# Performance work log

Hardware: AMD Instinct MI355X
Metric: run time of the kernel (lower is better)

Reference implementation:

```python
"""Hybrid parallel-branch DiT-style backbone over latent tokens with a shared-trunk context prefix.

Each of DEPTH layers (same weights for context and latent tokens):
  adaLN(shift,scale,gate) from SiLU(c) (latent) or SiLU(c_ctx) (context)
  RMSNorm -> modulate -> ONE combined input projection whose columns feed three parallel mixers:
     A: FNet Fourier mixing (real part of 2-D DFT over positions x group channels, 4 groups of 128)
     B: short gated conv  B * dwconv3(C * xbar)
     C: differential attention (8 heads, 2-D axial rotary on latent tokens; latent queries see
        context keys + all latent keys in one softmax, context queries see context keys only)
  each branch -> its own projection to D_MODEL, merged by per-channel sigmoid gates (from the
  same projection), ONE output projection, gated residual add
  RMSNorm -> modulate -> gated MLP with centred depthwise width-3 conv before the activation,
  gated residual add
final RMSNorm on the latent stream.

Inputs: x (BATCH, SEQ, D_MODEL), c (BATCH, D_MODEL), ctx (BATCH, CTX_LEN, D_MODEL),
c_ctx (D_MODEL,), per-layer weights stacked along a leading DEPTH axis.
Output: (BATCH, SEQ, D_MODEL) latent stream.
"""
import math
import jax, jax.numpy as jnp
from jax import lax
import numpy as np

D_MODEL = 2048
BATCH = 2
SEQ = 4096
DEPTH = 4

GRID_W = 64
CTX_LEN = 256

FOURIER_GROUPS = 4
FOURIER_GROUP_W = D_MODEL // 16
FOURIER_W = FOURIER_GROUPS * FOURIER_GROUP_W
CONV_W = D_MODEL // 4
N_HEADS = 8
HEAD_DIM = D_MODEL // (4 * N_HEADS)
VAL_DIM = 2 * HEAD_DIM
ATTN_QK_W = N_HEADS * 2 * HEAD_DIM
ATTN_V_W = N_HEADS * VAL_DIM
ROPE_THETA = 10000.0
Q_BLOCK = 128
ATTN_SCALE = HEAD_DIM ** -0.5
SUBLN_EPS = 1e-5
N_BRANCH = 3
Q_OFF = FOURIER_W + 3 * CONV_W
K_OFF = Q_OFF + ATTN_QK_W
V_END = K_OFF + ATTN_QK_W + ATTN_V_W
N_IN = V_END + N_BRANCH * D_MODEL
D_FF = ((8 * D_MODEL // 3 + 255) // 256) * 256
EPS = 1e-6


def rmsnorm(x, g, eps=EPS):
    xf = x.astype(jnp.float32)
    y = xf * lax.rsqrt(jnp.mean(xf * xf, axis=-1, keepdims=True) + eps)
    return (y * g.astype(jnp.float32)).astype(x.dtype)


def modulate(x, shift, scale):
    return x * (1.0 + scale) + shift


def dwconv3(x, w):
    xp = jnp.pad(x, ((0, 0), (1, 1), (0, 0)))
    return xp[:, :-2] * w[0] + xp[:, 1:-1] * w[1] + xp[:, 2:] * w[2]


def split_in(p):
    sizes = (FOURIER_W, CONV_W, CONV_W, CONV_W, ATTN_QK_W, ATTN_QK_W, ATTN_V_W,
             D_MODEL, D_MODEL, D_MODEL)
    return jnp.split(p, [int(s) for s in np.cumsum(sizes)[:-1]], axis=-1)


def fourier_mix(u):
    b, l, _ = u.shape
    ug = u.reshape(b, l, FOURIER_GROUPS, FOURIER_GROUP_W).astype(jnp.float32)
    f = jnp.fft.fft2(ug, axes=(1, 3), norm="ortho")
    return jnp.real(f).reshape(b, l, FOURIER_W).astype(u.dtype)


def axial_rope_tables(length):
    rows = length // GRID_W
    row = jnp.repeat(jnp.arange(rows), GRID_W).astype(jnp.float32)
    col = jnp.tile(jnp.arange(GRID_W), rows).astype(jnp.float32)
    n_freq = HEAD_DIM // 4
    inv = ROPE_THETA ** (-(2.0 * jnp.arange(n_freq, dtype=jnp.float32)) / (HEAD_DIM // 2))
    ang = jnp.stack([row[:, None] * inv, col[:, None] * inv], axis=1)
    return jnp.cos(ang), jnp.sin(ang)


def rope2d(x, cos, sin):
    b, l, h, c, d = x.shape
    xr = x.reshape(b, l, h, c, 2, 2, d // 4).astype(jnp.float32)
    x1, x2 = xr[..., 0, :], xr[..., 1, :]
    cs = cos[None, :, None, None]
    sn = sin[None, :, None, None]
    out = jnp.stack([x1 * cs - x2 * sn, x2 * cs + x1 * sn], axis=-2)
    return out.reshape(b, l, h, c, d).astype(x.dtype)


def diff_lambda(lam, lam_init):
    lf = lam.astype(jnp.float32)
    return jnp.exp(jnp.sum(lf[0] * lf[1])) - jnp.exp(jnp.sum(lf[2] * lf[3])) + lam_init


def diff_attend(q, k, v, lam, subln_g, lam_init):
    s = jnp.einsum('bqhcd,bkhcd->bhcqk', q.astype(jnp.float32), k.astype(jnp.float32)) * ATTN_SCALE
    p = jax.nn.softmax(s, axis=-1)
    a = p[:, :, 0] - lam * p[:, :, 1]
    o = jnp.einsum('bhqk,bkhe->bqhe', a, v.astype(jnp.float32))
    o = o * lax.rsqrt(jnp.mean(o * o, axis=-1, keepdims=True) + SUBLN_EPS)
    o = o * subln_g.astype(jnp.float32) * (1.0 - lam_init)
    return o.reshape(o.shape[0], o.shape[1], N_HEADS * VAL_DIM).astype(v.dtype)


def diff_attend_blocks(q, k, v, lam, subln_g, lam_init):
    b, l = q.shape[0], q.shape[1]
    nblk = l // Q_BLOCK
    qb = q.reshape(b, nblk, Q_BLOCK, N_HEADS, 2, HEAD_DIM).transpose(1, 0, 2, 3, 4, 5)
    ob = lax.map(lambda qq: diff_attend(qq, k, v, lam, subln_g, lam_init), qb)
    return ob.transpose(1, 0, 2, 3).reshape(b, l, N_HEADS * VAL_DIM)


def merge_branches(f_in, cb, cc, cx, attn_o, g_f, g_c, g_a, conv_w, w_bf, w_bc, w_ba, w_o):
    y_f = fourier_mix(f_in) @ w_bf
    y_c = (cb * dwconv3(cc * cx, conv_w)) @ w_bc
    y_a = attn_o @ w_ba
    merged = jax.nn.sigmoid(g_f) * y_f + jax.nn.sigmoid(g_c) * y_c + jax.nn.sigmoid(g_a) * y_a
    return merged @ w_o


def conv_ffn(xm, w_up, conv_w, w_down):
    u = dwconv3(xm @ w_up, conv_w)
    a, v = jnp.split(u, 2, axis=-1)
    return (jax.nn.silu(a) * v) @ w_down


def setup_inputs(seed: int = 0) -> dict:
    key = jax.random.key(seed)
    ks = jax.random.split(key, 20)
    f32 = jnp.float32
    nrm = lambda k, shape, s: jax.random.normal(k, shape, f32) * s
    return {
        "x": nrm(ks[0], (BATCH, SEQ, D_MODEL), 1.0),
        "c": nrm(ks[1], (BATCH, D_MODEL), 1.0),
        "ctx": nrm(ks[2], (BATCH, CTX_LEN, D_MODEL), 1.0),
        "c_ctx": nrm(ks[3], (D_MODEL,), 1.0),
        "w_mod": nrm(ks[4], (DEPTH, D_MODEL, 6 * D_MODEL), 0.5 * D_MODEL ** -0.5),
        "b_mod": nrm(ks[5], (DEPTH, 6 * D_MODEL), 0.01),
        "g_norm1": 1.0 + nrm(ks[6], (DEPTH, D_MODEL), 0.02),
        "g_norm2": 1.0 + nrm(ks[7], (DEPTH, D_MODEL), 0.02),
        "w_in": nrm(ks[8], (DEPTH, D_MODEL, N_IN), D_MODEL ** -0.5),
        "conv_mix_w": nrm(ks[9], (DEPTH, 3, CONV_W), 3 ** -0.5),
        "lambdas": nrm(ks[10], (DEPTH, 4, HEAD_DIM), 0.1),
        "subln_g": 1.0 + nrm(ks[11], (DEPTH, VAL_DIM), 0.02),
        "w_br_fourier": nrm(ks[12], (DEPTH, FOURIER_W, D_MODEL), FOURIER_W ** -0.5),
        "w_br_conv": nrm(ks[13], (DEPTH, CONV_W, D_MODEL), CONV_W ** -0.5),
        "w_br_attn": nrm(ks[14], (DEPTH, ATTN_V_W, D_MODEL), ATTN_V_W ** -0.5),
        "w_out": nrm(ks[15], (DEPTH, D_MODEL, D_MODEL), D_MODEL ** -0.5),
        "w_ffn_up": nrm(ks[16], (DEPTH, D_MODEL, 2 * D_FF), D_MODEL ** -0.5),
        "ffn_conv_w": nrm(ks[17], (DEPTH, 3, 2 * D_FF), 3 ** -0.5),
        "w_ffn_down": nrm(ks[18], (DEPTH, D_FF, D_MODEL), D_FF ** -0.5),
        "g_final": 1.0 + nrm(ks[19], (D_MODEL,), 0.02),
    }


def reference(x, c, ctx, c_ctx, w_mod, b_mod, g_norm1, g_norm2, w_in, conv_mix_w, lambdas,
              subln_g, w_br_fourier, w_br_conv, w_br_attn, w_out, w_ffn_up, ffn_conv_w,
              w_ffn_down, g_final):
    b, l, _ = x.shape
    n_ctx = ctx.shape[1]
    cos, sin = axial_rope_tables(l)
    silu_c = jax.nn.silu(c)
    silu_cc = jax.nn.silu(c_ctx)
    h, hc = x, ctx
    for i in range(DEPTH):
        last = i == DEPTH - 1
        lam_init = 0.8 - 0.6 * math.exp(-0.3 * i)
        lam = diff_lambda(lambdas[i], lam_init)
        sh1, sc1, gt1, sh2, sc2, gt2 = jnp.split((silu_c @ w_mod[i] + b_mod[i])[:, None, :], 6, axis=-1)
        shc1, scc1, gtc1, shc2, scc2, gtc2 = jnp.split(silu_cc @ w_mod[i] + b_mod[i], 6, axis=-1)

        xc = modulate(rmsnorm(hc, g_norm1[i]), shc1, scc1)
        if last:
            kc, vc = jnp.split(xc @ w_in[i][:, K_OFF:V_END], [ATTN_QK_W], axis=-1)
        else:
            fc, cbc, ccc, cxc, qc, kc, vc, gfc, gcc, gac = split_in(xc @ w_in[i])
        kc = kc.reshape(b, n_ctx, N_HEADS, 2, HEAD_DIM)
        vc = vc.reshape(b, n_ctx, N_HEADS, VAL_DIM)

        xl = modulate(rmsnorm(h, g_norm1[i]), sh1, sc1)
        fl, cbl, ccl, cxl, ql, kl, vl, gfl, gcl, gal = split_in(xl @ w_in[i])
        ql = rope2d(ql.reshape(b, l, N_HEADS, 2, HEAD_DIM), cos, sin)
        kl = rope2d(kl.reshape(b, l, N_HEADS, 2, HEAD_DIM), cos, sin)
        k_all = jnp.concatenate([kc, kl], axis=1)
        v_all = jnp.concatenate([vc, vl.reshape(b, l, N_HEADS, VAL_DIM)], axis=1)
        ol = diff_attend_blocks(ql, k_all, v_all, lam, subln_g[i], lam_init)
        h = h + gt1 * merge_branches(fl, cbl, ccl, cxl, ol, gfl, gcl, gal, conv_mix_w[i],
                                     w_br_fourier[i], w_br_conv[i], w_br_attn[i], w_out[i])
        h = h + gt2 * conv_ffn(modulate(rmsnorm(h, g_norm2[i]), sh2, sc2),
                               w_ffn_up[i], ffn_conv_w[i], w_ffn_down[i])

        if not last:
            qc = qc.reshape(b, n_ctx, N_HEADS, 2, HEAD_DIM)
            oc = diff_attend(qc, kc, vc, lam, subln_g[i], lam_init)
            hc = hc + gtc1 * merge_branches(fc, cbc, ccc, cxc, oc, gfc, gcc, gac, conv_mix_w[i],
                                            w_br_fourier[i], w_br_conv[i], w_br_attn[i], w_out[i])
            hc = hc + gtc2 * conv_ffn(modulate(rmsnorm(hc, g_norm2[i]), shc2, scc2),
                                      w_ffn_up[i], ffn_conv_w[i], w_ffn_down[i])
    return rmsnorm(h, g_final)
```

## Files before the change

kernel.hip:

```cpp
#include <hip/hip_runtime.h>
#include <cstdio>
#include <cstdint>

#ifndef MK_ONE_LAUNCH
#define MK_ONE_LAUNCH 1
#endif
#ifndef MK_SIMPLE_GEMM
#define MK_SIMPLE_GEMM 0
#endif
#ifndef MK_FUSE_ACT
#define MK_FUSE_ACT (!MK_SIMPLE_GEMM)
#endif
#ifndef MK_FFT
#define MK_FFT (!MK_SIMPLE_GEMM)
#endif
#ifndef PROBE_STEP
#define PROBE_STEP (-1)
#endif
#ifndef PROBE_REP
#define PROBE_REP 1
#endif
#ifndef MK_SIMPLE_ATTN
#define MK_SIMPLE_ATTN 0
#endif
// ... 694 lines not shown
__device__ __forceinline__ void norm_mod_phase(const Params& p, const Ctx& F0, int layer, int which) {
    const Ctx F = fresh(F0);
    const bf16* h = (const bf16*)(p.ws + WS_H); bf16* xn = (bf16*)(p.ws + WS_XN);
    const float* g = p.in[which == 0 ? I_G1 : I_G2] + (size_t)layer * DM;
    const float* modl = (const float*)(p.ws + WS_MOD) + (size_t)layer * 3 * NMOD;
    const int shoff = which == 0 ? 0 : 3 * DM, scoff = shoff + DM;
    LAS float* tab = (LAS float*)F.lds;
    for (int u = F.vcu; u < 256; u += F.G) {
        __syncthreads();
        { const int c4 = 4 * F.tid, li = (F.tid & 1) * 1024 + 4 * (F.tid >> 1);
          const f32x4 gg = *(const f32x4*)(g + c4);
#pragma unroll
          for (int s2 = 0; s2 < 2; ++s2) { const float* md = modl + (size_t)(s2 == 0 ? (u >> 7) : 2) * NMOD;
              const f32x4 sc = *(const f32x4*)(md + scoff + c4), sh = *(const f32x4*)(md + shoff + c4);
              *(LAS f32x4*)(tab + s2 * 4096 + li) = gg * (1.0f + sc); *(LAS f32x4*)(tab + s2 * 4096 + 2048 + li) = sh; } }
        __syncthreads();
        const int row0 = 32 * u + 4 * F.wave;
        if (layer == 0 && which == 0) {
            for (int r = 0; r < 4; ++r) norm_row_f32(p.in[I_X] + (size_t)(row0 + r) * DM, xn + (size_t)(row0 + r) * DM, tab, F.lane);
            if (F.wave < 2) norm_row_f32(p.in[I_CTX] + (size_t)(2 * u + F.wave) * DM, xn + (size_t)(ML + 2 * u + F.wave) * DM, tab + 4096, F.lane);
        } else {
            norm_rows_bf16<4>(h, xn, tab, row0, F.lane);
            if (F.wave < 2 && !(which == 1 && layer + 1 == DEPTH)) norm_rows_bf16<1>(h, xn, tab + 4096, ML + 2 * u + F.wave, F.lane);
        }
    }
}
__device__ __forceinline__ void mixer_prep_phase(const Params& p, const Ctx& F0, int layer) {
    const Ctx F = fresh(F0);
    const int gw = F.vcu * NWAVES + F.wave, NGW = F.G * NWAVES;
    const int gt = F.vcu * NTHR + F.tid, NGT = F.G * NTHR;
    const bf16* P = (const bf16*)(p.ws + WS_P);
    bf16* Qr = (bf16*)(p.ws + WS_QR); bf16* Kc = (bf16*)(p.ws + WS_KC); bf16* Vt = (bf16*)(p.ws + WS_VT); bf16* br = (bf16*)(p.ws + WS_BR);
    const float2* rope = (const float2*)(p.ws + WS_ROPE);
    for (int it = gt; it < MROWS * 128; it += NGT) {
        const int row = it >> 7, w = it & 127, tens = w >> 6, sub = w & 63, hh = sub >> 3, cc = (sub >> 2) & 1, ax = (sub >> 1) & 1, jh = sub & 1;
        const int base = hh * 128 + cc * 64 + ax * 32 + jh * 8;
        const RowInfo ri = row_info(row);
        const bf16* src = P + (size_t)row * NIN + (tens == 0 ? Q_OFF : K_OFF) + base;
        float x1[8], x2[8]; unpack8(*(const u32x4*)src, x1); unpack8(*(const u32x4*)(src + 16), x2);
        float o1[8], o2[8];
        if (!ri.ctx) { const int pa = ax == 0 ? (ri.pos >> 6) : (ri.pos & 63);
#pragma unroll
            for (int e = 0; e < 8; ++e) { const float2 cs = rope[pa * 16 + jh * 8 + e]; o1[e] = x1[e] * cs.x - x2[e] * cs.y; o2[e] = x2[e] * cs.x + x1[e] * cs.y; } }
        else {
#pragma unroll
            for (int e = 0; e < 8; ++e) { o1[e] = x1[e]; o2[e] = x2[e]; } }
        bf16* dst;
        if (tens == 0) {
#pragma unroll
            for (int e = 0; e < 8; ++e) { o1[e] *= QSCALE; o2[e] *= QSCALE; }
            dst = Qr + (size_t)row * QKW + base; }
        else dst = Kc + ((size_t)(ri.b * LK + ri.kv) * QKW + base);
        *(u32x4*)dst = pack8(o1); *(u32x4*)(dst + 16) = pack8(o2);
    }
    const float* cw = p.in[I_CONVW] + (size_t)layer * 3 * 512;
    for (int it = gt; it < MROWS * 64; it += NGT) {
        const int row = it >> 6, j0 = (it & 63) * 8; const RowInfo ri = row_info(row);
        const bf16* pr = P + (size_t)row * NIN + j0;
        float cb[8], a[8], b[8], acc[8];
        unpack8(*(const u32x4*)(pr + CB_OFF), cb);
        unpack8(*(const u32x4*)(pr + CC_OFF), a); unpack8(*(const u32x4*)(pr + CX_OFF), b);
#pragma unroll
        for (int e = 0; e < 8; ++e) acc[e] = a[e] * b[e] * cw[512 + j0 + e];
        if (ri.pos > 0) { unpack8(*(const u32x4*)(pr - NIN + CC_OFF), a); unpack8(*(const u32x4*)(pr - NIN + CX_OFF), b);
#pragma unroll
            for (int e = 0; e < 8; ++e) acc[e] += a[e] * b[e] * cw[j0 + e]; }
        if (ri.pos + 1 < ri.L) { unpack8(*(const u32x4*)(pr + NIN + CC_OFF), a); unpack8(*(const u32x4*)(pr + NIN + CX_OFF), b);
#pragma unroll
            for (int e = 0; e < 8; ++e) acc[e] += a[e] * b[e] * cw[1024 + j0 + e]; }
#pragma unroll
        for (int e = 0; e < 8; ++e) acc[e] *= cb[e];
        *(u32x4*)(br + (size_t)row * DM + 512 + j0) = pack8(acc);
    }
    LAS bf16* scr = (LAS bf16*)(F.lds + F.wave * 16384);
    for (int it = gw; it < (MROWS / 64) * 16; it += NGW) {
        const int tt = it >> 4, ct = it & 15, row0 = tt * 64; const RowInfo ri = row_info(row0);
#pragma unroll
        for (int i = 0; i < 8; ++i) { const int t = i * 8 + (F.lane >> 3), ch = F.lane & 7;
            const u32x4 w = *(const u32x4*)(P + (size_t)(row0 + t) * NIN + V_OFF + ct * 64 + ch * 8);
            const unsigned ww[4] = {w.x, w.y, w.z, w.w};
#pragma unroll
            for (int e = 0; e < 8; ++e) scr[(ch * 8 + e) * 72 + t] = (bf16)((ww[e >> 1] >> ((e & 1) * 16)) & 0xffffu); }
        LDS_WAIT(); asm volatile("" ::: "memory");
#pragma unroll
        for (int i = 0; i < 8; ++i) { const int col = i * 8 + (F.lane >> 3), ch = F.lane & 7;
            const u32x4 w = *(const LAS u32x4*)(scr + col * 72 + ch * 8);
            *(u32x4*)(Vt + ((size_t)(ri.b * QKW + ct * 64 + col) * LK + ri.kv + ch * 8)) = w; }
        LDS_WAIT(); asm volatile("" ::: "memory");
    }
}
__device__ __forceinline__ void ffn_act_phase(const Params& p, const Ctx& F0, int layer) {
    const Ctx F = fresh(F0);
    const int gt = F.vcu * NTHR + F.tid, NGT = F.G * NTHR;
    const bf16* Y = (const bf16*)(p.ws + WS_P); bf16* act = (bf16*)(p.ws + WS_ACT);
    const float* cw = p.in[I_FCONVW] + (size_t)layer * 3 * NUP;
    for (int it = gt; it < MROWS * (DFF / 8); it += NGT) {
        const int row = it / (DFF / 8), j0 = (it % (DFF / 8)) * 8; const RowInfo ri = row_info(row);
        const bf16* pr = Y + (size_t)row * NUP + j0;
        float a[8], v[8], ua[8], uv[8];
        unpack8(*(const u32x4*)pr, a); unpack8(*(const u32x4*)(pr + DFF), v);
#pragma unroll
        for (int e = 0; e < 8; ++e) { ua[e] = a[e] * cw[NUP + j0 + e]; uv[e] = v[e] * cw[NUP + DFF + j0 + e]; }
        if (ri.pos > 0) { unpack8(*(const u32x4*)(pr - NUP), a); unpack8(*(const u32x4*)(pr - NUP + DFF), v);
#pragma unroll
            for (int e = 0; e < 8; ++e) { ua[e] += a[e] * cw[j0 + e]; uv[e] += v[e] * cw[DFF + j0 + e]; } }
        if (ri.pos + 1 < ri.L) { unpack8(*(const u32x4*)(pr + NUP), a); unpack8(*(const u32x4*)(pr + NUP + DFF), v);
#pragma unroll
            for (int e = 0; e < 8; ++e) { ua[e] += a[e] * cw[2 * NUP + j0 + e]; uv[e] += v[e] * cw[2 * NUP + DFF + j0 + e]; } }
        float o[8];
#pragma unroll
        for (int e = 0; e < 8; ++e) o[e] = ua[e] * sigmoidf_(ua[e]) * uv[e];
        *(u32x4*)(act + (size_t)row * DFF + j0) = pack8(o);
    }
}
__device__ __forceinline__ void act_fix_phase(const Params& p, const Ctx& F0, int layer) {
    const Ctx F = fresh(F0);
    const int gt = F.vcu * NTHR + F.tid, NGT = F.G * NTHR;
    const float* halo = (const float*)(p.ws + WS_HALO); bf16* act = (bf16*)(p.ws + WS_ACT);
    const float* cw = p.in[I_FCONVW] + (size_t)layer * 3 * NUP;
    for (int it = gt; it < 30 * 2 * DFF; it += NGT) {
        const int j = it % DFF, rb = it / DFF, side = rb & 1, bi = rb >> 1, pm = bi + bi / 15;
        float ua, uv; int row;
        if (side == 0) {
            const float* hp = halo + (size_t)pm * 8 * DFF, *hn = halo + (size_t)(pm + 1) * 8 * DFF;
            ua = hp[(3 * 2 + 0) * DFF + j] + cw[2 * NUP + j] * hn[(0 * 2 + 0) * DFF + j]; uv = hp[(3 * 2 + 1) * DFF + j] + cw[2 * NUP + DFF + j] * hn[(0 * 2 + 1) * DFF + j]; row = pm * 256 + 255;
        } else {
            const float* hp = halo + (size_t)pm * 8 * DFF, *hn = halo + (size_t)(pm + 1) * 8 * DFF;
            ua = hn[(2 * 2 + 0) * DFF + j] + cw[j] * hp[(1 * 2 + 0) * DFF + j]; uv = hn[(2 * 2 + 1) * DFF + j] + cw[DFF + j] * hp[(1 * 2 + 1) * DFF + j]; row = (pm + 1) * 256;
        }
        act[(size_t)row * DFF + j] = (bf16)pk2(ua * sigmoidf_(ua) * uv, 0.f);
    }
}
__device__ __forceinline__ void final_norm_phase(const Params& p, const Ctx& F0) {
    const Ctx F = fresh(F0);
    const int gw = F.vcu * NWAVES + F.wave, NGW = F.G * NWAVES;
    const bf16* h = (const bf16*)(p.ws + WS_H); const float* g = p.in[I_GFIN];
    for (int row = gw; row < ML; row += NGW) {
        const u32x4* xr = (const u32x4*)(h + (size_t)row * DM) + F.lane;
        float v[4][8]; float ss = 0.f;
#pragma unroll
        for (int j = 0; j < 4; ++j) { unpack8(xr[64 * j], v[j]);
#pragma unroll
            for (int e = 0; e < 8; ++e) ss += v[j][e] * v[j][e]; }
        const float rstd = rsqrtf(wave_sum(ss) * (1.0f / DM) + EPS_RMS);
#pragma unroll
        for (int j = 0; j < 4; ++j) { const int col = 8 * (F.lane + 64 * j); const f32x4 g0 = *(const f32x4*)(g + col), g1 = *(const f32x4*)(g + col + 4);
            f32x4* orow = (f32x4*)(p.out + (size_t)row * DM + col);
            orow[0] = (f32x4){v[j][0], v[j][1], v[j][2], v[j][3]} * rstd * g0; orow[1] = (f32x4){v[j][4], v[j][5], v[j][6], v[j][7]} * rstd * g1; }
    }
}

constexpr float AT_TRIG = 65536.0f;
constexpr int AT_KP = 144;
constexpr int AT_K0 = 0, AT_K1 = 64 * AT_KP, AT_V = 2 * 64 * AT_KP, AT_STG = AT_V + 128 * AT_KP;
__device__ __forceinline__ float swap32_max(float v) { auto rr = __builtin_amdgcn_permlane32_swap(__float_as_uint(v), __float_as_uint(v), false, false); return fmaxf(__uint_as_float(rr[0]), __uint_as_float(rr[1])); }
__device__ __forceinline__ float swap32_sum(float v) { auto rr = __builtin_amdgcn_permlane32_swap(__float_as_uint(v), __float_as_uint(v), false, false); return __uint_as_float(rr[0]) + __uint_as_float(rr[1]); }
__device__ __forceinline__ void attn_unit(const Params& p, const Ctx& F0, int layer, int b, int h, int qrow0, int nk) {
    const Ctx F = fresh(F0);
    const bf16* Qr = (const bf16*)(p.ws + WS_QR); const bf16* Kc = (const bf16*)(p.ws + WS_KC) + (size_t)b * LK * QKW + h * 128; const bf16* Vt = (const bf16*)(p.ws + WS_VT) + (size_t)(b * QKW + h * 128) * LK;
    bf16* br = (bf16*)(p.ws + WS_BR);
    const int tid = F.tid, lane = F.lane, wid = F.wave, comp = wid >> 2, qw = wid & 3, r32 = lane & 31, hi = lane >> 5;
    LAS unsigned char* lds = F.lds;
    const int srow = tid >> 3, sch = tid & 7;
    const bf16* gk = Kc + (size_t)srow * QKW + sch * 8;
    const bf16* gv = Vt + (size_t)srow * LK + sch * 8;
    const int sk = srow * AT_KP + sch * 16;
    u32x4 st0, st1, st2, st3;
#define AT_LOAD(t) do { const bf16* k_ = gk + (size_t)(t) * 64 * QKW; const bf16* v_ = gv + (t) * 64; st0 = *(const u32x4*)k_; st1 = *(const u32x4*)(k_ + 64); st2 = *(const u32x4*)v_; st3 = *(const u32x4*)(v_ + (size_t)64 * LK); } while (0)
#define AT_STORE(s) do { LAS unsigned char* d_ = lds + (s) * AT_STG; *(LAS u32x4*)(d_ + AT_K0 + sk) = st0; *(LAS u32x4*)(d_ + AT_K1 + sk) = st1; *(LAS u32x4*)(d_ + AT_V + sk) = st2; *(LAS u32x4*)(d_ + AT_V + 64 * AT_KP + sk) = st3; } while (0)
    const int nt = nk / 64;
    AT_LOAD(0);
    bf16x8 qf[4];
    { const bf16* qp = Qr + (size_t)(qrow0 + qw * 32 + r32) * QKW + h * 128 + comp * 64 + hi * 8;
#pragma unroll
      for (int d0 = 0; d0 < 4; ++d0) qf[d0] = *(const bf16x8*)(qp + d0 * 16); }
    AT_STORE(0);
    f32x16 ot[4];
#pragma unroll
    for (int i = 0; i < 4; ++i)
#pragma unroll
        for (int r = 0; r < 16; ++r) ot[i][r] = 0.f;
    float mrun = 0.f, lrun = 0.f;
    const int krow = (r32 & 19) | ((r32 & 4) << 1) | ((r32 & 8) >> 1);
    const int kfo = (comp ? AT_K1 : AT_K0) + krow * AT_KP + hi * 16;
    const int vfo = AT_V + r32 * AT_KP + hi * 16;
    bf16x8 pprev[4];
#pragma unroll
    for (int i = 0; i < 4; ++i) pprev[i] = (bf16x8){0, 0, 0, 0, 0, 0, 0, 0};
    bf16x8 va0, va1, va2, va3, vb0, vb1, vb2, vb3;
    va0 = va1 = va2 = va3 = (bf16x8){0, 0, 0, 0, 0, 0, 0, 0};
#define AT_VRD(vb_, f_) (*(const LAS bf16x8*)((vb_) + ((f_) & 3) * 32 * AT_KP + ((f_) >> 2) * 32))
#define AT_SB() __builtin_amdgcn_sched_barrier(0)
#define AT_PVPRE(stage_) do { const LAS unsigned char* vb_ = lds + (stage_) * AT_STG + vfo; va0 = AT_VRD(vb_, 0); va1 = AT_VRD(vb_, 1); va2 = AT_VRD(vb_, 2); va3 = AT_VRD(vb_, 3); } while (0)
#define AT_MF(i_, v_, g_, pf_) ot[i_] = __builtin_amdgcn_mfma_f32_32x32x16_bf16(v_, pf_[g_], ot[i_], 0, 0, 0)
#define AT_PV(stage_, pf_) do { const LAS unsigned char* vb_ = lds + (stage_) * AT_STG + vfo; AT_SB(); \
        vb0 = AT_VRD(vb_, 4);  AT_MF(0, va0, 0, pf_); AT_SB(); vb1 = AT_VRD(vb_, 5);  AT_MF(1, va1, 0, pf_); AT_SB(); vb2 = AT_VRD(vb_, 6);  AT_MF(2, va2, 0, pf_); AT_SB(); vb3 = AT_VRD(vb_, 7);  AT_MF(3, va3, 0, pf_); AT_SB(); \
        va0 = AT_VRD(vb_, 8);  AT_MF(0, vb0, 1, pf_); AT_SB(); va1 = AT_VRD(vb_, 9);  AT_MF(1, vb1, 1, pf_); AT_SB(); va2 = AT_VRD(vb_, 10); AT_MF(2, vb2, 1, pf_); AT_SB(); va3 = AT_VRD(vb_, 11); AT_MF(3, vb3, 1, pf_); AT_SB(); \
        vb0 = AT_VRD(vb_, 12); AT_MF(0, va0, 2, pf_); AT_SB(); vb1 = AT_VRD(vb_, 13); AT_MF(1, va1, 2, pf_); AT_SB(); vb2 = AT_VRD(vb_, 14); AT_MF(2, va2, 2, pf_); AT_SB(); vb3 = AT_VRD(vb_, 15); AT_MF(3, va3, 2, pf_); AT_SB(); \
        AT_MF(0, vb0, 3, pf_); AT_MF(1, vb1, 3, pf_); AT_MF(2, vb2, 3, pf_); AT_MF(3, vb3, 3, pf_); AT_SB(); } while (0)
    __syncthreads();
    int s_prev = 2, s_cur = 0, s_next = 1;
    for (int t = 0; t < nt; ++t) {
        if (t + 1 < nt) AT_LOAD(t + 1);
        bf16x8 kf[8];
        { const LAS unsigned char* kb_ = lds + s_cur * AT_STG + kfo;
#pragma unroll
          for (int f = 0; f < 8; ++f) kf[f] = *(const LAS bf16x8*)(kb_ + (f >> 2) * 32 * AT_KP + (f & 3) * 32); }
        if (comp && t > 0) AT_PV(s_prev, pprev);
        const LAS unsigned char* sb = lds + s_cur * AT_STG;
        f32x16 sc[2];
        const bool ref0 = !__any(mrun != 0.f);
#define AT_QK() do { AT_SB(); _Pragma("unroll") for (int d0 = 0; d0 < 4; ++d0) { sc[0] = __builtin_amdgcn_mfma_f32_32x32x16_bf16(kf[d0], qf[d0], sc[0], 0, 0, 0); sc[1] = __builtin_amdgcn_mfma_f32_32x32x16_bf16(kf[4 + d0], qf[d0], sc[1], 0, 0, 0); } AT_SB(); } while (0)
        if (ref0) {
#pragma unroll
            for (int r = 0; r < 16; ++r) { sc[0][r] = 0.f; sc[1][r] = 0.f; }
            AT_QK();
        } else {
#pragma unroll
            for (int r = 0; r < 16; ++r) { sc[0][r] = -mrun; sc[1][r] = -mrun; }
            AT_QK();
        }
#undef AT_QK
        if (!comp) AT_PVPRE(s_cur);
        f32x16 ex[2];
#pragma unroll
        for (int kh = 0; kh < 2; ++kh)
#pragma unroll
            for (int r = 0; r < 16; ++r) ex[kh][r] = __builtin_amdgcn_exp2f(sc[kh][r]);
        float ps;
        { float a0 = ex[0][0], a1 = ex[1][0];
#pragma unroll
          for (int r = 1; r < 16; ++r) { a0 += ex[0][r]; if ((r & 3) == 3) asm volatile("" : "+v"(a0)); }
#pragma unroll
          for (int r = 1; r < 16; ++r) { a1 += ex[1][r]; if ((r & 3) == 1) asm volatile("" : "+v"(a1)); }
          ps = a0 + a1; }
        const float pst = swap32_sum(ps);
        if (t == 0 || __any(!(pst < AT_TRIG))) {
            float mx = fmaxf(sc[0][0], sc[1][0]);
#pragma unroll
            for (int r = 1; r < 16; ++r) mx = fmaxf(mx, fmaxf(sc[0][r], sc[1][r]));
            mx = swap32_max(mx);
            const float dl = (!(pst < AT_TRIG) || (t == 0 && fabsf(mx) > 16.f)) ? mx : 0.f;
            mrun += dl;
            const float alpha = __builtin_amdgcn_exp2f(-dl);
            lrun *= alpha;
            ps = 0.f;
#pragma unroll
            for (int kh = 0; kh < 2; ++kh)
#pragma unroll
                for (int r = 0; r < 16; ++r) { const float e = __builtin_amdgcn_exp2f(sc[kh][r] - dl); ex[kh][r] = e; ps += e; }
            if (t > 0) {
#pragma unroll
                for (int i = 0; i < 4; ++i)
#pragma unroll
                    for (int r = 0; r < 16; ++r) ot[i][r] *= alpha;
            }
        }
        lrun += ps;
#pragma unroll
        for (int kh = 0; kh < 2; ++kh)
#pragma unroll
            for (int s2 = 0; s2 < 2; ++s2) {
                u32x4 pw; pw.x = pk2(ex[kh][8 * s2 + 0], ex[kh][8 * s2 + 1]); pw.y = pk2(ex[kh][8 * s2 + 2], ex[kh][8 * s2 + 3]); pw.z = pk2(ex[kh][8 * s2 + 4], ex[kh][8 * s2 + 5]); pw.w = pk2(ex[kh][8 * s2 + 6], ex[kh][8 * s2 + 7]);
                pprev[kh * 2 + s2] = __builtin_bit_cast(bf16x8, pw);
            }
        if (!comp) AT_PV(s_cur, pprev);
        if (t + 1 < nt) AT_STORE(s_next);
        if (comp) AT_PVPRE(s_cur);
        __syncthreads();
        { const int tmp = s_prev; s_prev = s_cur; s_cur = s_next; s_next = tmp; }
    }
    if (comp) AT_PV(s_prev, pprev);
    __syncthreads();
#undef AT_PV
#undef AT_PVPRE
#undef AT_MF
#undef AT_VRD
    const float ltot = swap32_sum(lrun);
    const float lam = ((const float*)(p.ws + WS_LAM))[layer];
    const float inv = comp ? lam / ltot : 1.0f / ltot;
    LAS float* xb = (LAS float*)lds;
    if (comp) {
#pragma unroll
        for (int i = 0; i < 4; ++i)
#pragma unroll
            for (int r = 0; r < 16; ++r) xb[(qw * 64 + i * 16 + r) * 64 + lane] = ot[i][r] * inv;
    }
    __syncthreads();
    if (!comp) {
        float ss = 0.f;
#pragma unroll
        for (int i = 0; i < 4; ++i)
#pragma unroll
            for (int r = 0; r < 16; ++r) { const float o = ot[i][r] * inv - xb[(qw * 64 + i * 16 + r) * 64 + lane]; ot[i][r] = o; ss += o * o; }
        ss = swap32_sum(ss);
        const float lam_init = 0.8f - 0.6f * __expf(-0.3f * (float)layer);
        const float rs = rsqrtf(ss * (1.0f / 128.0f) + EPS_SUBLN) * (1.0f - lam_init);
        const float* sg = p.in[I_SUBG] + layer * VD;
        bf16* op = br + (size_t)(qrow0 + qw * 32 + r32) * DM + 1024 + h * 128;
#pragma unroll
        for (int i = 0; i < 4; ++i)
#pragma unroll
            for (int g4 = 0; g4 < 4; ++g4) { const int dv = 32 * i + 8 * g4 + 4 * hi; const f32x4 gg = *(const f32x4*)(sg + dv);
                u32x2 w; w.x = pk2(ot[i][4 * g4 + 0] * rs * gg[0], ot[i][4 * g4 + 1] * rs * gg[1]); w.y = pk2(ot[i][4 * g4 + 2] * rs * gg[2], ot[i][4 * g4 + 3] * rs * gg[3]);
                *(u32x2*)(op + dv) = w; }
    }
    __syncthreads();
#undef AT_LOAD
#undef AT_STORE
}
__device__ __forceinline__ void attn_phase(const Params& p, const Ctx& F, int layer) {
    const int nunit = layer + 1 < DEPTH ? 512 + 32 : 512;
    for (int u = F.vcu; u < nunit; u += F.G) {
        if (u < 512) { const int bh = u >> 5, qb = u & 31, b = bh >> 3, h = bh & 7; attn_unit(p, F, layer, b, h, b * SEQ + qb * 128, LK); }
        else { const int v = u - 512, bh = v >> 1, qb = v & 1, b = bh >> 3, h = bh & 7; attn_unit(p, F, layer, b, h, ML + b * CTXL + qb * 128, CTXL); }
    }
}

constexpr int FM_PITCH = 288, FM_WA = 0, FM_WC = 128 * FM_PITCH, FM_IMG = FM_WC + 64 * FM_PITCH, FM_IMGB = 64 * FM_PITCH;
__device__ __forceinline__ void fmix_phase(const Params& p, const Ctx& F0) {
    const Ctx F = fresh(F0);
    LAS unsigned char* lds = F.lds;
    const bf16* T = (const bf16*)(p.ws + WS_T); bf16* br = (bf16*)(p.ws + WS_BR); const float2* tw = (const float2*)(p.ws + WS_FTW);
    for (int idx = F.tid; idx < 128 * 16; idx += NTHR) { const int r = idx >> 4, ch = idx & 15; *(LAS u32x4*)(lds + FM_WA + r * FM_PITCH + ch * 16) = *(const u32x4*)((const bf16*)(p.ws + WS_FWA) + r * 128 + ch * 8); }
    for (int idx = F.tid; idx < 64 * 16; idx += NTHR) { const int r = idx >> 4, ch = idx & 15; *(LAS u32x4*)(lds + FM_WC + r * FM_PITCH + ch * 16) = *(const u32x4*)((const bf16*)(p.ws + WS_FWC) + r * 128 + ch * 8); }
    const int c = F.wave >> 1, h = F.wave & 1, l15 = F.lane & 15, kq = F.lane >> 4;
    LAS unsigned char* img = lds + FM_IMG + c * FM_IMGB;
    for (int u = F.vcu; u < 256; u += F.G) {
        const int batch = u >> 7, n0 = (u & 127) * 4;
        __syncthreads();
#pragma unroll
        for (int it = 0; it < 8; ++it) { const int cc = it >> 1, part = it & 1, a = F.lane, bg = F.wave;
            const u32x4 w = *(const u32x4*)(T + ((size_t)(batch * 512 + n0 + cc) * (2 * SEQ) + part * SEQ + 64 * a + 8 * bg));
            LAS bf16* d = (LAS bf16*)(lds + FM_IMG + cc * FM_IMGB + (8 * bg) * FM_PITCH + (part * 64 + a) * 2);
            const unsigned ww[4] = {w.x, w.y, w.z, w.w};
#pragma unroll
            for (int e = 0; e < 8; ++e) d[e * (FM_PITCH / 2)] = (bf16)((ww[e >> 1] >> ((e & 1) * 16)) & 0xffffu); }
        __syncthreads();
        f32x4 ya[4][4];
#pragma unroll
        for (int mi = 0; mi < 4; ++mi)
#pragma unroll
            for (int nt = 0; nt < 4; ++nt) ya[mi][nt] = (f32x4){0.f, 0.f, 0.f, 0.f};
#pragma unroll
        for (int ks = 0; ks < 4; ++ks) {
            bf16x8 af[4], bfr[4];
#pragma unroll
            for (int mi = 0; mi < 4; ++mi) { const int mt = (mi >> 1) * 4 + 2 * h + (mi & 1); af[mi] = *(const LAS bf16x8*)(lds + FM_WA + (16 * mt + l15) * FM_PITCH + (32 * ks + 8 * kq) * 2); }
#pragma unroll
            for (int nt = 0; nt < 4; ++nt) bfr[nt] = *(const LAS bf16x8*)(img + (16 * nt + l15) * FM_PITCH + (32 * ks + 8 * kq) * 2);
#pragma unroll
            for (int mi = 0; mi < 4; ++mi)
#pragma unroll
                for (int nt = 0; nt < 4; ++nt) ya[mi][nt] = __builtin_amdgcn_mfma_f32_16x16x32_bf16(af[mi], bfr[nt], ya[mi][nt], 0, 0, 0);
        }
        __syncthreads();
#pragma unroll
        for (int mi = 0; mi < 2; ++mi)
#pragma unroll
            for (int nt = 0; nt < 4; ++nt)
#pragma unroll
                for (int r = 0; r < 4; ++r) { const int ap = 16 * (2 * h + mi) + 4 * kq + r, b = 16 * nt + l15; const float2 cs = tw[ap * b];
                    const float yre = ya[mi][nt][r], yim = ya[2 + mi][nt][r];
                    LAS bf16* d = (LAS bf16*)(img + ap * FM_PITCH + b * 2);
                    d[0] = (bf16)f2bf(yre * cs.x + yim * cs.y); d[64] = (bf16)f2bf(yim * cs.x - yre * cs.y); }
        __syncthreads();
        f32x4 xa[2][4];
#pragma unroll
        for (int mi = 0; mi < 2; ++mi)
#pragma unroll
            for (int nt = 0; nt < 4; ++nt) xa[mi][nt] = (f32x4){0.f, 0.f, 0.f, 0.f};
#pragma unroll
        for (int ks = 0; ks < 4; ++ks) {
            bf16x8 af[2], bfr[4];
#pragma unroll
            for (int mi = 0; mi < 2; ++mi) af[mi] = *(const LAS bf16x8*)(img + (16 * (2 * h + mi) + l15) * FM_PITCH + (32 * ks + 8 * kq) * 2);
#pragma unroll
            for (int nt = 0; nt < 4; ++nt) bfr[nt] = *(const LAS bf16x8*)(lds + FM_WC + (16 * nt + l15) * FM_PITCH + (32 * ks + 8 * kq) * 2);
#pragma unroll
            for (int mi = 0; mi < 2; ++mi)
#pragma unroll
                for (int nt = 0; nt < 4; ++nt) xa[mi][nt] = __builtin_amdgcn_mfma_f32_16x16x32_bf16(af[mi], bfr[nt], xa[mi][nt], 0, 0, 0);
        }
        __syncthreads();
        LAS bf16* xs = (LAS bf16*)(lds + FM_IMG);
#pragma unroll
        for (int mi = 0; mi < 2; ++mi)
#pragma unroll
            for (int nt = 0; nt < 4; ++nt)
#pragma unroll
                for (int r = 0; r < 4; ++r) { const int ap = 16 * (2 * h + mi) + 4 * kq + r, bp = 16 * nt + l15; xs[(ap + 64 * bp) * 4 + c] = (bf16)f2bf(xa[mi][nt][r]); }
        __syncthreads();
#pragma unroll
        for (int it = 0; it < 8; ++it) { const int lp = F.tid + NTHR * it; *(u32x2*)(br + (size_t)(batch * SEQ + lp) * DM + n0) = *(const LAS u32x2*)(xs + lp * 4); }
    }
    __syncthreads();
}

constexpr int CG_STG = 32768, CG_B = 16384;
template <int MODE> __device__ __forceinline__ void ctx_gemm(const Params& p, const Ctx& F0, int layer) {
    const Ctx F = fresh(F0);
    const bf16* A; const bf16* Bt; int lda, K;
    if (MODE == 0) { A = (const bf16*)(p.ws + WS_BR); Bt = wl(p, layer, W_BM); lda = DM; K = DM; }
    else if (MODE == 1) { A = (const bf16*)(p.ws + WS_MRG); Bt = wl(p, layer, W_OUT); lda = DM; K = DM; }
    else if (MODE == 2) { A = (const bf16*)(p.ws + WS_ACT); Bt = wl(p, layer, W_DOWN); lda = DFF; K = DFF; }
    else { A = (const bf16*)(p.ws + WS_DC); Bt = (const bf16*)(p.ws + WS_TC); lda = 2 * CTXL; K = 2 * CTXL; }
    const int NU = MODE == 3 ? 64 : 256;
    const int ldb = lda, fr = F.lane & 15, fq = F.lane >> 4, nch = K / 128;
    LAS unsigned char* lds = F.lds;
    const int rb = F.wave >> 1, cb0 = 2 * (F.wave & 1);
    const int dr = 8 * F.wave + (F.lane >> 4), dp = F.lane & 15;
    for (int u = F.vcu; u < NU; u += F.G) {
        int row0 = ML + (u & 7) * 64, col0 = ((u >> 5) * 4 + ((u >> 3) & 3)) * 64;
        size_t arow = (size_t)row0, brow = (size_t)col0;
        if (MODE == 3) { const int b3 = u >> 5, rk = (u >> 3) & 3, ck = u & 7; row0 = ML + b3 * CTXL + rk * 64; col0 = ck * 64; arow = (size_t)rk * 64; brow = (size_t)b3 * 512 + ck * 64; }
        const bf16* ga0 = A + (size_t)(arow + dr) * lda + ((dp ^ (dr & 15)) << 3); const bf16* ga1 = A + (size_t)(arow + dr + 4) * lda + ((dp ^ ((dr + 4) & 15)) << 3);
        const bf16* gb0 = Bt + (size_t)(brow + dr) * ldb + ((dp ^ (dr & 15)) << 3); const bf16* gb1 = Bt + (size_t)(brow + dr + 4) * ldb + ((dp ^ ((dr + 4) & 15)) << 3);
#define CG_DMA(t) do { LAS unsigned char* d_ = lds + ((t) & 3) * CG_STG + F.wave * 2048; const int ko_ = (t) * 128; \
        __builtin_amdgcn_global_load_lds((const unsigned*)(ga0 + ko_), (LAS unsigned*)(d_), 16, 0, 0); __builtin_amdgcn_global_load_lds((const unsigned*)(ga1 + ko_), (LAS unsigned*)(d_ + 1024), 16, 0, 0); \
        __builtin_amdgcn_global_load_lds((const unsigned*)(gb0 + ko_), (LAS unsigned*)(d_ + CG_B), 16, 0, 0); __builtin_amdgcn_global_load_lds((const unsigned*)(gb1 + ko_), (LAS unsigned*)(d_ + CG_B + 1024), 16, 0, 0); } while (0)
        asm volatile("s_waitcnt vmcnt(0) lgkmcnt(0)\n\ts_barrier" ::: "memory");
        const int nsc = nch / 2;
        CG_DMA(0); CG_DMA(1);
        f32x4 acc[2] = {{0.f, 0.f, 0.f, 0.f}, {0.f, 0.f, 0.f, 0.f}}, tot[2] = {{0.f, 0.f, 0.f, 0.f}, {0.f, 0.f, 0.f, 0.f}};
        asm volatile("s_waitcnt vmcnt(0)\n\ts_barrier" ::: "memory");
        const int ao = (16 * rb + fr) * 256, bo = CG_B + (16 * cb0 + fr) * 256;
        for (int sc = 0; sc < nsc; ++sc) {
            if (sc + 1 < nsc) { CG_DMA(2 * sc + 2); CG_DMA(2 * sc + 3); }
#pragma unroll
            for (int hh = 0; hh < 2; ++hh) {
                const LAS unsigned char* sb = lds + ((2 * sc + hh) & 3) * CG_STG;
#pragma unroll
                for (int ks = 0; ks < 4; ++ks) { const int po = ((4 * ks + fq) ^ fr) << 4;
                    const bf16x8 af = *(const LAS bf16x8*)(sb + ao + po), b0 = *(const LAS bf16x8*)(sb + bo + po), b1 = *(const LAS bf16x8*)(sb + bo + 16 * 256 + po);
                    acc[0] = __builtin_amdgcn_mfma_f32_16x16x32_bf16(b0, af, acc[0], 0, 0, 0); acc[1] = __builtin_amdgcn_mfma_f32_16x16x32_bf16(b1, af, acc[1], 0, 0, 0); }
            }
            if (MODE == 0 && (sc == 1 || sc == 3 || sc == 7)) {
                const int goff = sc == 1 ? 0 : (sc == 3 ? DM : 2 * DM);
#pragma unroll
                for (int j = 0; j < 2; ++j) { const unsigned gw = *(const unsigned*)((const unsigned char*)(p.ws + WS_G8) + (size_t)(row0 + 16 * rb + fr) * NG8 + goff + col0 + 16 * (cb0 + j) + 4 * fq);
#pragma unroll
                    for (int i = 0; i < 4; ++i) { tot[j][i] += ((float)((gw >> (8 * i)) & 255u) * (1.0f / 255.0f)) * acc[j][i]; acc[j][i] = 0.f; } }
            }
            asm volatile("s_waitcnt vmcnt(0) lgkmcnt(0)\n\ts_barrier" ::: "memory");
        }
#undef CG_DMA
#pragma unroll
        for (int j = 0; j < 2; ++j) { const int row = row0 + 16 * rb + fr, col = col0 + 16 * (cb0 + j) + 4 * fq;
            if (MODE == 0) { u32x2 w; w.x = pk2(tot[j][0], tot[j][1]); w.y = pk2(tot[j][2], tot[j][3]); *(u32x2*)((bf16*)(p.ws + WS_MRG) + (size_t)row * DM + col) = w; }
            else if (MODE == 3) { u32x2 w; w.x = pk2(acc[j][0], acc[j][1]); w.y = pk2(acc[j][2], acc[j][3]); *(u32x2*)((bf16*)(p.ws + WS_BR) + (size_t)row * DM + col) = w; }
            else { const f32x4 gt = *(const f32x4*)((const float*)(p.ws + WS_MOD) + ((size_t)layer * 3 + 2) * NMOD + (MODE == 1 ? 2 * DM : 5 * DM) + col);
                bf16* hp = (bf16*)(p.ws + WS_H) + (size_t)row * DM + col;
                f32x4 sv;
                if (MODE == 1 && layer == 0) sv = *(const f32x4*)(p.in[I_CTX] + (size_t)(row - ML) * DM + col);
                else { const u32x2 hw = *(const u32x2*)hp; sv = (f32x4){bflo(hw.x), bfhi(hw.x), bflo(hw.y), bfhi(hw.y)}; }
                const f32x4 r = sv + gt * acc[j];
                u32x2 w; w.x = pk2(r[0], r[1]); w.y = pk2(r[2], r[3]); *(u32x2*)hp = w; } }
    }
    asm volatile("s_waitcnt vmcnt(0) lgkmcnt(0)" ::: "memory");
    __syncthreads();
}

// ... 117 lines not shown
```

Before: 6.276 ms.

## Use direct global-to-LDS loads and software-pipeline softmax under PV MFMAs in attention

The attention inner loop now loads K/V tiles with global_load_lds_dwordx4 straight into a swizzled, unpadded LDS layout, so the register staging and separate LDS store are gone. The loop is restructured into a peeled first iteration plus a steady state where the exp2 and row-sum of the current scores are interleaved between the PV MFMAs of the previous tile. Both wave groups now issue PV in the same place instead of being split by component. The aim is to overlap transcendental work with matrix ops and cut VGPR and LDS-store traffic. The cost is hand-written inline asm that touches M0, an XOR swizzle that must match the read-side fragment offsets, and more register pressure from keeping the scores live across the PV block.

```diff
diff --git a/kernel.hip b/kernel.hip
--- a/kernel.hip
+++ b/kernel.hip
@@ -870,7 +870,7 @@
 
 constexpr float AT_TRIG = 65536.0f;
 constexpr int AT_KP = 144;
-constexpr int AT_K0 = 0, AT_K1 = 64 * AT_KP, AT_V = 2 * 64 * AT_KP, AT_STG = AT_V + 128 * AT_KP;
+constexpr int AT_K0 = 0, AT_K1 = 8192, AT_V = 16384, AT_STG = 32768;
 __device__ __forceinline__ float swap32_max(float v) { auto rr = __builtin_amdgcn_permlane32_swap(__float_as_uint(v), __float_as_uint(v), false, false); return fmaxf(__uint_as_float(rr[0]), __uint_as_float(rr[1])); }
 __device__ __forceinline__ float swap32_sum(float v) { auto rr = __builtin_amdgcn_permlane32_swap(__float_as_uint(v), __float_as_uint(v), false, false); return __uint_as_float(rr[0]) + __uint_as_float(rr[1]); }
 __device__ __forceinline__ void attn_unit(const Params& p, const Ctx& F0, int layer, int b, int h, int qrow0, int nk) {
@@ -879,20 +879,22 @@
     bf16* br = (bf16*)(p.ws + WS_BR);
     const int tid = F.tid, lane = F.lane, wid = F.wave, comp = wid >> 2, qw = wid & 3, r32 = lane & 31, hi = lane >> 5;
     LAS unsigned char* lds = F.lds;
-    const int srow = tid >> 3, sch = tid & 7;
-    const bf16* gk = Kc + (size_t)srow * QKW + sch * 8;
-    const bf16* gv = Vt + (size_t)srow * LK + sch * 8;
-    const int sk = srow * AT_KP + sch * 16;
-    u32x4 st0, st1, st2, st3;
-#define AT_LOAD(t) do { const bf16* k_ = gk + (size_t)(t) * 64 * QKW; const bf16* v_ = gv + (t) * 64; st0 = *(const u32x4*)k_; st1 = *(const u32x4*)(k_ + 64); st2 = *(const u32x4*)v_; st3 = *(const u32x4*)(v_ + (size_t)64 * LK); } while (0)
-#define AT_STORE(s) do { LAS unsigned char* d_ = lds + (s) * AT_STG; *(LAS u32x4*)(d_ + AT_K0 + sk) = st0; *(LAS u32x4*)(d_ + AT_K1 + sk) = st1; *(LAS u32x4*)(d_ + AT_V + sk) = st2; *(LAS u32x4*)(d_ + AT_V + 64 * AT_KP + sk) = st3; } while (0)
+    const int drow = wid * 8 + (lane >> 3), dch = ((lane & 7) ^ ((drow >> 1) & 7)) * 8;
+    const bf16* gk = Kc + (size_t)drow * QKW + dch;
+    const bf16* gv = Vt + (size_t)drow * LK + dch;
+    const unsigned lds0 = (unsigned)(size_t)lds;
+    const unsigned dk = lds0 + AT_K0 + wid * 1024, dv_ = lds0 + AT_V + wid * 1024;
+#define AT_GLDS(g_, l_) do { unsigned sv_; const unsigned lb_ = (unsigned)__builtin_amdgcn_readfirstlane((int)(l_)); \
+        asm volatile("s_mov_b32 %0, m0\n\ts_mov_b32 m0, %2\n\ts_nop 0\n\tglobal_load_lds_dwordx4 %1, off\n\ts_mov_b32 m0, %0" : "=&s"(sv_) : "v"(g_), "s"(lb_) : "memory"); } while (0)
+#define AT_DMA(t, s) do { const bf16* k_ = gk + (size_t)(t) * 64 * QKW; const bf16* v_ = gv + (t) * 64; const unsigned so_ = (unsigned)((s) * AT_STG); \
+        AT_GLDS(k_, dk + so_); AT_GLDS(k_ + 64, dk + so_ + (AT_K1 - AT_K0)); AT_GLDS(v_, dv_ + so_); AT_GLDS(v_ + (size_t)64 * LK, dv_ + so_ + 8192); } while (0)
+#define AT_WAIT_BAR() asm volatile("s_waitcnt vmcnt(0) lgkmcnt(0)\n\ts_barrier" ::: "memory")
     const int nt = nk / 64;
-    AT_LOAD(0);
+    AT_DMA(0, 0);
     bf16x8 qf[4];
     { const bf16* qp = Qr + (size_t)(qrow0 + qw * 32 + r32) * QKW + h * 128 + comp * 64 + hi * 8;
 #pragma unroll
       for (int d0 = 0; d0 < 4; ++d0) qf[d0] = *(const bf16x8*)(qp + d0 * 16); }
-    AT_STORE(0);
     f32x16 ot[4];
 #pragma unroll
     for (int i = 0; i < 4; ++i)
@@ -900,14 +902,17 @@
         for (int r = 0; r < 16; ++r) ot[i][r] = 0.f;
     float mrun = 0.f, lrun = 0.f;
     const int krow = (r32 & 19) | ((r32 & 4) << 1) | ((r32 & 8) >> 1);
-    const int kfo = (comp ? AT_K1 : AT_K0) + krow * AT_KP + hi * 16;
-    const int vfo = AT_V + r32 * AT_KP + hi * 16;
+    const int zk = hi ^ ((krow >> 1) & 7), zv = hi ^ ((r32 >> 1) & 7);
+    const int kfo = (comp ? AT_K1 : AT_K0) + krow * 128, vfo = AT_V + r32 * 128;
+    int kpo[4], vpo[4];
+#pragma unroll
+    for (int j = 0; j < 4; ++j) { kpo[j] = ((2 * j) ^ zk) * 16; vpo[j] = ((2 * j) ^ zv) * 16; }
     bf16x8 pprev[4];
 #pragma unroll
     for (int i = 0; i < 4; ++i) pprev[i] = (bf16x8){0, 0, 0, 0, 0, 0, 0, 0};
     bf16x8 va0, va1, va2, va3, vb0, vb1, vb2, vb3;
     va0 = va1 = va2 = va3 = (bf16x8){0, 0, 0, 0, 0, 0, 0, 0};
-#define AT_VRD(vb_, f_) (*(const LAS bf16x8*)((vb_) + ((f_) & 3) * 32 * AT_KP + ((f_) >> 2) * 32))
+#define AT_VRD(vb_, f_) (*(const LAS bf16x8*)((vb_) + ((f_) & 3) * 4096 + vpo[(f_) >> 2]))
 #define AT_SB() __builtin_amdgcn_sched_barrier(0)
 #define AT_PVPRE(stage_) do { const LAS unsigned char* vb_ = lds + (stage_) * AT_STG + vfo; va0 = AT_VRD(vb_, 0); va1 = AT_VRD(vb_, 1); va2 = AT_VRD(vb_, 2); va3 = AT_VRD(vb_, 3); } while (0)
 #define AT_MF(i_, v_, g_, pf_) ot[i_] = __builtin_amdgcn_mfma_f32_32x32x16_bf16(v_, pf_[g_], ot[i_], 0, 0, 0)
@@ -916,49 +921,59 @@
         va0 = AT_VRD(vb_, 8);  AT_MF(0, vb0, 1, pf_); AT_SB(); va1 = AT_VRD(vb_, 9);  AT_MF(1, vb1, 1, pf_); AT_SB(); va2 = AT_VRD(vb_, 10); AT_MF(2, vb2, 1, pf_); AT_SB(); va3 = AT_VRD(vb_, 11); AT_MF(3, vb3, 1, pf_); AT_SB(); \
         vb0 = AT_VRD(vb_, 12); AT_MF(0, va0, 2, pf_); AT_SB(); vb1 = AT_VRD(vb_, 13); AT_MF(1, va1, 2, pf_); AT_SB(); vb2 = AT_VRD(vb_, 14); AT_MF(2, va2, 2, pf_); AT_SB(); vb3 = AT_VRD(vb_, 15); AT_MF(3, va3, 2, pf_); AT_SB(); \
         AT_MF(0, vb0, 3, pf_); AT_MF(1, vb1, 3, pf_); AT_MF(2, vb2, 3, pf_); AT_MF(3, vb3, 3, pf_); AT_SB(); } while (0)
-    __syncthreads();
-    int s_prev = 2, s_cur = 0, s_next = 1;
-    for (int t = 0; t < nt; ++t) {
-        if (t + 1 < nt) AT_LOAD(t + 1);
-        bf16x8 kf[8];
-        { const LAS unsigned char* kb_ = lds + s_cur * AT_STG + kfo;
-#pragma unroll
-          for (int f = 0; f < 8; ++f) kf[f] = *(const LAS bf16x8*)(kb_ + (f >> 2) * 32 * AT_KP + (f & 3) * 32); }
-        if (comp && t > 0) AT_PV(s_prev, pprev);
-        const LAS unsigned char* sb = lds + s_cur * AT_STG;
-        f32x16 sc[2];
-        const bool ref0 = !__any(mrun != 0.f);
-#define AT_QK() do { AT_SB(); _Pragma("unroll") for (int d0 = 0; d0 < 4; ++d0) { sc[0] = __builtin_amdgcn_mfma_f32_32x32x16_bf16(kf[d0], qf[d0], sc[0], 0, 0, 0); sc[1] = __builtin_amdgcn_mfma_f32_32x32x16_bf16(kf[4 + d0], qf[d0], sc[1], 0, 0, 0); } AT_SB(); } while (0)
-        if (ref0) {
-#pragma unroll
-            for (int r = 0; r < 16; ++r) { sc[0][r] = 0.f; sc[1][r] = 0.f; }
+    AT_WAIT_BAR();
+    int s_prev = 0, s_cur = 1, s_next = 2;
+    bf16x8 kf[8]; f32x16 sc[2];
+#define AT_MFMA(a_, b_, c_) __builtin_amdgcn_mfma_f32_32x32x16_bf16(a_, b_, c_, 0, 0, 0)
+#define AT_KRD(stage_) do { const LAS unsigned char* kb_ = lds + (stage_) * AT_STG + kfo; _Pragma("unroll") for (int f = 0; f < 8; ++f) kf[f] = *(const LAS bf16x8*)(kb_ + (f >> 2) * 4096 + kpo[f & 3]); } while (0)
+#define AT_QKC() do { AT_SB(); _Pragma("unroll") for (int d0 = 0; d0 < 4; ++d0) { sc[0] = AT_MFMA(kf[d0], qf[d0], sc[0]); sc[1] = AT_MFMA(kf[4 + d0], qf[d0], sc[1]); } AT_SB(); } while (0)
+#define AT_QK() do { if (!__any(mrun != 0.f)) { _Pragma("unroll") for (int r = 0; r < 16; ++r) { sc[0][r] = 0.f; sc[1][r] = 0.f; } AT_QKC(); } \
+                     else { _Pragma("unroll") for (int r = 0; r < 16; ++r) { sc[0][r] = -mrun; sc[1][r] = -mrun; } AT_QKC(); } } while (0)
+#define AT_PACK() do { _Pragma("unroll") for (int kh = 0; kh < 2; ++kh) _Pragma("unroll") for (int s2 = 0; s2 < 2; ++s2) { u32x4 pw; \
+        pw.x = pk2(sc[kh][8 * s2 + 0], sc[kh][8 * s2 + 1]); pw.y = pk2(sc[kh][8 * s2 + 2], sc[kh][8 * s2 + 3]); pw.z = pk2(sc[kh][8 * s2 + 4], sc[kh][8 * s2 + 5]); pw.w = pk2(sc[kh][8 * s2 + 6], sc[kh][8 * s2 + 7]); \
+        pprev[kh * 2 + s2] = __builtin_bit_cast(bf16x8, pw); } } while (0)
+#define AT_E2(k_) do { sc[(k_) >> 3][2 * ((k_) & 7)] = __builtin_amdgcn_exp2f(sc[(k_) >> 3][2 * ((k_) & 7)]); sc[(k_) >> 3][2 * ((k_) & 7) + 1] = __builtin_amdgcn_exp2f(sc[(k_) >> 3][2 * ((k_) & 7) + 1]); } while (0)
+#define AT_A2(k_) do { if ((k_) < 8) { a0 += sc[0][2 * ((k_) & 7)]; a0 += sc[0][2 * ((k_) & 7) + 1]; } else { a1 += sc[1][2 * ((k_) & 7)]; a1 += sc[1][2 * ((k_) & 7) + 1]; } } while (0)
+#define AT_GAP(k_) do { AT_E2(k_); if ((k_) > 0) AT_A2((k_) > 0 ? (k_) - 1 : 0); asm volatile("" : "+v"(sc[(k_) >> 3]), "+v"(a0), "+v"(a1)); AT_SB(); } while (0)
+#define AT_PVX(stage_, pf_) do { const LAS unsigned char* vb_ = lds + (stage_) * AT_STG + vfo; AT_SB(); \
+        vb0 = AT_VRD(vb_, 4);  AT_MF(0, va0, 0, pf_); AT_GAP(0);  vb1 = AT_VRD(vb_, 5);  AT_MF(1, va1, 0, pf_); AT_GAP(1);  vb2 = AT_VRD(vb_, 6);  AT_MF(2, va2, 0, pf_); AT_GAP(2);  vb3 = AT_VRD(vb_, 7);  AT_MF(3, va3, 0, pf_); AT_GAP(3); \
+        va0 = AT_VRD(vb_, 8);  AT_MF(0, vb0, 1, pf_); AT_GAP(4);  va1 = AT_VRD(vb_, 9);  AT_MF(1, vb1, 1, pf_); AT_GAP(5);  va2 = AT_VRD(vb_, 10); AT_MF(2, vb2, 1, pf_); AT_GAP(6);  va3 = AT_VRD(vb_, 11); AT_MF(3, vb3, 1, pf_); AT_GAP(7); \
+        vb0 = AT_VRD(vb_, 12); AT_MF(0, va0, 2, pf_); AT_GAP(8);  vb1 = AT_VRD(vb_, 13); AT_MF(1, va1, 2, pf_); AT_GAP(9);  vb2 = AT_VRD(vb_, 14); AT_MF(2, va2, 2, pf_); AT_GAP(10); vb3 = AT_VRD(vb_, 15); AT_MF(3, va3, 2, pf_); AT_GAP(11); \
+        AT_MF(0, vb0, 3, pf_); AT_GAP(12); AT_MF(1, vb1, 3, pf_); AT_GAP(13); AT_MF(2, vb2, 3, pf_); AT_GAP(14); AT_MF(3, vb3, 3, pf_); AT_GAP(15); AT_A2(15); } while (0)
+    {
+        if (nt > 1) AT_DMA(1, 1);
+        AT_KRD(0); AT_QK();
+        float mx = fmaxf(sc[0][0], sc[1][0]);
+#pragma unroll
+        for (int r = 1; r < 16; ++r) mx = fmaxf(mx, fmaxf(sc[0][r], sc[1][r]));
+        mx = swap32_max(mx);
+        const float dl = fabsf(mx) > 16.f ? mx : 0.f;
+        mrun = dl;
+        float ps = 0.f;
+#pragma unroll
+        for (int kh = 0; kh < 2; ++kh)
+#pragma unroll
+            for (int r = 0; r < 16; ++r) { const float e = __builtin_amdgcn_exp2f(sc[kh][r] - dl); sc[kh][r] = e; ps += e; }
+        lrun = ps;
+        AT_PACK();
+        AT_PVPRE(0);
+        AT_WAIT_BAR();
+    }
+    for (int t = 1; t < nt; ++t) {
+        if (t + 1 < nt) AT_DMA(t + 1, s_next);
+        AT_KRD(s_cur);
+        AT_QK();
+        float a0 = 0.f, a1 = 0.f;
+        AT_PVX(s_prev, pprev);
+        float ps = a0 + a1;
+        const float pst = swap32_sum(ps);
+        if (__any(!(pst < AT_TRIG))) {
             AT_QK();
-        } else {
-#pragma unroll
-            for (int r = 0; r < 16; ++r) { sc[0][r] = -mrun; sc[1][r] = -mrun; }
-            AT_QK();
-        }
-#undef AT_QK
-        if (!comp) AT_PVPRE(s_cur);
-        f32x16 ex[2];
-#pragma unroll
-        for (int kh = 0; kh < 2; ++kh)
-#pragma unroll
-            for (int r = 0; r < 16; ++r) ex[kh][r] = __builtin_amdgcn_exp2f(sc[kh][r]);
-        float ps;
-        { float a0 = ex[0][0], a1 = ex[1][0];
-#pragma unroll
-          for (int r = 1; r < 16; ++r) { a0 += ex[0][r]; if ((r & 3) == 3) asm volatile("" : "+v"(a0)); }
-#pragma unroll
-          for (int r = 1; r < 16; ++r) { a1 += ex[1][r]; if ((r & 3) == 1) asm volatile("" : "+v"(a1)); }
-          ps = a0 + a1; }
-        const float pst = swap32_sum(ps);
-        if (t == 0 || __any(!(pst < AT_TRIG))) {
             float mx = fmaxf(sc[0][0], sc[1][0]);
 #pragma unroll
             for (int r = 1; r < 16; ++r) mx = fmaxf(mx, fmaxf(sc[0][r], sc[1][r]));
             mx = swap32_max(mx);
-            const float dl = (!(pst < AT_TRIG) || (t == 0 && fabsf(mx) > 16.f)) ? mx : 0.f;
+            const float dl = !(pst < AT_TRIG) ? mx : 0.f;
             mrun += dl;
             const float alpha = __builtin_amdgcn_exp2f(-dl);
             lrun *= alpha;
@@ -966,29 +981,28 @@
 #pragma unroll
             for (int kh = 0; kh < 2; ++kh)
 #pragma unroll
-                for (int r = 0; r < 16; ++r) { const float e = __builtin_amdgcn_exp2f(sc[kh][r] - dl); ex[kh][r] = e; ps += e; }
-            if (t > 0) {
-#pragma unroll
-                for (int i = 0; i < 4; ++i)
-#pragma unroll
-                    for (int r = 0; r < 16; ++r) ot[i][r] *= alpha;
-            }
+                for (int r = 0; r < 16; ++r) { const float e = __builtin_amdgcn_exp2f(sc[kh][r] - dl); sc[kh][r] = e; ps += e; }
+#pragma unroll
+            for (int i = 0; i < 4; ++i)
+#pragma unroll
+                for (int r = 0; r < 16; ++r) ot[i][r] *= alpha;
         }
         lrun += ps;
-#pragma unroll
-        for (int kh = 0; kh < 2; ++kh)
-#pragma unroll
-            for (int s2 = 0; s2 < 2; ++s2) {
-                u32x4 pw; pw.x = pk2(ex[kh][8 * s2 + 0], ex[kh][8 * s2 + 1]); pw.y = pk2(ex[kh][8 * s2 + 2], ex[kh][8 * s2 + 3]); pw.z = pk2(ex[kh][8 * s2 + 4], ex[kh][8 * s2 + 5]); pw.w = pk2(ex[kh][8 * s2 + 6], ex[kh][8 * s2 + 7]);
-                pprev[kh * 2 + s2] = __builtin_bit_cast(bf16x8, pw);
-            }
-        if (!comp) AT_PV(s_cur, pprev);
-        if (t + 1 < nt) AT_STORE(s_next);
-        if (comp) AT_PVPRE(s_cur);
-        __syncthreads();
+        AT_PACK();
+        AT_PVPRE(s_cur);
+        AT_WAIT_BAR();
         { const int tmp = s_prev; s_prev = s_cur; s_cur = s_next; s_next = tmp; }
     }
-    if (comp) AT_PV(s_prev, pprev);
+    AT_PV(s_prev, pprev);
+#undef AT_PVX
+#undef AT_GAP
+#undef AT_A2
+#undef AT_E2
+#undef AT_PACK
+#undef AT_QK
+#undef AT_QKC
+#undef AT_KRD
+#undef AT_MFMA
     __syncthreads();
 #undef AT_PV
 #undef AT_PVPRE
@@ -1024,8 +1038,9 @@
                 *(u32x2*)(op + dv) = w; }
     }
     __syncthreads();
-#undef AT_LOAD
-#undef AT_STORE
+#undef AT_DMA
+#undef AT_GLDS
+#undef AT_WAIT_BAR
 }
 __device__ __forceinline__ void attn_phase(const Params& p, const Ctx& F, int layer) {
     const int nunit = layer + 1 < DEPTH ? 512 + 32 : 512;
```

New measurement: 6.152 ms (median of 2 runs). 1.02x faster.
